# Optimization experiments

Hardware: AMD Instinct MI355X
Metric: run time of the kernel (lower is better)

## Reference

```python
"""One inference step of a hybrid diffusion / flow-matching backbone (context-as-prefix, adaLN).

Each of the DEPTH layers runs three token mixers in parallel on the same RMS-normalised,
adaLN-modulated input, all fed by ONE combined input projection:
  A) 2-D neighbourhood attention over the latent grid (8 heads x 64) with a learned per-head
     relative-position bias; latent queries additionally attend to ALL context keys in the same softmax.
  B) multi-scale pooling mixer (4 channel groups, centred mean windows 2/4/8/16, minus token).
  C) Conformer convolution module (GLU -> depthwise conv width 31 -> LayerNorm -> swish).
Each branch is projected to D_MODEL, merged with per-channel sigmoid gates (from the input), then one
output projection; gated residual; then a SwiGLU FFN sub-layer; one final RMSNorm.
Context tokens use c_ctx for modulation and only see context tokens; latent tokens use c.

Inputs:
  x_prompt (BATCH, SEQ, D_MODEL)        context tokens of new requests (group i)
  x_sample (DEC_BATCH, DEC_SEQ, D_MODEL) noisy latent tokens (group ii), grid width GRID_W
  cache_k, cache_v (DEC_BATCH, DEPTH, PAST_LEN, NA_HEADS, NA_HEAD_DIM) cached context keys / values
  c (DEC_BATCH, D_MODEL) conditioning vectors; c_ctx (D_MODEL,) learned context conditioning
  followed by the per-layer weights (stacked over DEPTH) and final_g.
Output tuple:
  (y_prompt (BATCH, SEQ, D_MODEL),
   y_sample (DEC_BATCH, DEC_SEQ, D_MODEL),
   new_k (BATCH, DEPTH, SEQ, NA_HEADS, NA_HEAD_DIM),
   new_v (BATCH, DEPTH, SEQ, NA_HEADS, NA_HEAD_DIM))
"""
import jax, jax.numpy as jnp
from jax import lax
import numpy as np

D_MODEL = 1024
BATCH = 16
SEQ = 256
DEPTH = 4
DEC_BATCH = 2
DEC_SEQ = 1024
PAST_LEN = 256

GRID_W = 64
NA_HEADS = 8
NA_HEAD_DIM = D_MODEL // 16
NA_WIDTH = NA_HEADS * NA_HEAD_DIM
NA_KH = 8
NA_KW = 16
POOL_WINDOWS = (2, 4, 8, 16)
POOL_GROUPS = 4
POOL_WIDTH = D_MODEL // 4
POOL_GROUP_DIM = POOL_WIDTH // POOL_GROUPS
CONV_WIDTH = D_MODEL // 4
CONV_K = 31
N_BRANCH = 3
N_IN = 3 * NA_WIDTH + POOL_WIDTH + 2 * CONV_WIDTH + N_BRANCH * D_MODEL
FFN_HIDDEN = ((8 * D_MODEL + 3 * 256 - 1) // (3 * 256)) * 256
N_MOD = 6
EPS = 1e-6
NEG_INF = -1e30


def _rmsnorm(x, g):
    xf = x.astype(jnp.float32)
    y = xf * lax.rsqrt(jnp.mean(xf * xf, axis=-1, keepdims=True) + EPS)
    return (y * g.astype(jnp.float32)).astype(x.dtype)


def _layernorm(x, g, b):
    xf = x.astype(jnp.float32)
    mu = jnp.mean(xf, axis=-1, keepdims=True)
    xc = xf - mu
    y = xc * lax.rsqrt(jnp.mean(xc * xc, axis=-1, keepdims=True) + EPS)
    return (y * g.astype(jnp.float32) + b.astype(jnp.float32)).astype(x.dtype)


def _modulation(cond, w_mod, b_mod):
    m = jax.nn.silu(cond) @ w_mod + b_mod
    return jnp.split(m[:, None, :], N_MOD, axis=-1)


def _split_in(u):
    B, L, _ = u.shape
    bounds = np.cumsum([NA_WIDTH, NA_WIDTH, NA_WIDTH, POOL_WIDTH, 2 * CONV_WIDTH]).tolist()
    q, k, v, p_in, c_in, g_in = jnp.split(u, bounds, axis=-1)
    shp = (B, L, NA_HEADS, NA_HEAD_DIM)
    return q.reshape(shp), k.reshape(shp), v.reshape(shp), p_in, c_in, g_in


def _context_attention(q, k, v):
    B, L, H, dh = q.shape
    s = jnp.einsum('bqhd,bkhd->bhqk', q, k).astype(jnp.float32) * (dh ** -0.5)
    p = jax.nn.softmax(s, axis=-1).astype(v.dtype)
    return jnp.einsum('bhqk,bkhd->bqhd', p, v).reshape(B, L, H * dh)


def _neighbourhood_attention(q, k, v, k_ctx, v_ctx, rpb):
    B, L, H, dh = q.shape
    rows = L // GRID_W
    kh = min(NA_KH, rows)
    r = jnp.arange(rows)
    row_start = jnp.clip(r - kh // 2, 0, rows - kh)
    row_idx = row_start[:, None] + jnp.arange(kh)[None, :]
    c = jnp.arange(GRID_W)
    col_start = jnp.clip(c - NA_KW // 2, 0, GRID_W - NA_KW)
    col_in = (c[None, :] >= col_start[:, None]) & (c[None, :] < col_start[:, None] + NA_KW)
    qg = q.reshape(B, rows, GRID_W, H, dh)
    kg = k.reshape(B, rows, GRID_W, H, dh)[:, row_idx]
    vg = v.reshape(B, rows, GRID_W, H, dh)[:, row_idx]
    scale = dh ** -0.5
    s_loc = jnp.einsum('brqhd,brjkhd->bhrqjk', qg, kg).astype(jnp.float32) * scale
    ri = (row_idx - r[:, None]) + NA_KH - 1
    ci = jnp.clip(c[None, :] - c[:, None], -(NA_KW - 1), NA_KW - 1) + NA_KW - 1
    bias = rpb[:, ri[:, None, :, None], ci[None, :, None, :]]
    s_loc = jnp.where(col_in[None, None, None, :, None, :],
                      s_loc + bias[None].astype(jnp.float32), NEG_INF)
    s_ctx = jnp.einsum('brqhd,bchd->bhrqc', qg, k_ctx).astype(jnp.float32) * scale
    n_loc = kh * GRID_W
    s = jnp.concatenate([s_loc.reshape(B, H, rows, GRID_W, n_loc), s_ctx], axis=-1)
    p = jax.nn.softmax(s, axis=-1)
    p_loc = p[..., :n_loc].reshape(B, H, rows, GRID_W, kh, GRID_W).astype(v.dtype)
    p_ctx = p[..., n_loc:].astype(v.dtype)
    o = (jnp.einsum('bhrqjk,brjkhd->brqhd', p_loc, vg)
         + jnp.einsum('bhrqc,bchd->brqhd', p_ctx, v_ctx))
    return o.reshape(B, L, H * dh)


def _pool_mixer(p_in, w_pool, pool_scale):
    B, L, C = p_in.shape
    pf = p_in.astype(jnp.float32)
    cs = jnp.concatenate([jnp.zeros((B, 1, C), jnp.float32), lax.cumsum(pf, axis=1)], axis=1)
    t = jnp.arange(L)
    outs = []
    for g, w in enumerate(POOL_WINDOWS):
        lo = jnp.clip(t - w // 2, 0, L)
        hi = jnp.clip(t - w // 2 + w, 0, L)
        seg = cs[:, :, g * POOL_GROUP_DIM:(g + 1) * POOL_GROUP_DIM]
        cnt = (hi - lo).astype(jnp.float32)[None, :, None]
        outs.append((seg[:, hi] - seg[:, lo]) / cnt)
    pooled = (jnp.concatenate(outs, axis=-1) - pf).astype(p_in.dtype)
    y = jnp.einsum('blgc,gcd->blgd', pooled.reshape(B, L, POOL_GROUPS, POOL_GROUP_DIM), w_pool)
    return y.reshape(B, L, POOL_WIDTH) * pool_scale


def _conv_mixer(c_in, w_dw, b_dw, conv_norm_g, conv_norm_b):
    a, g = jnp.split(c_in, 2, axis=-1)
    h = a * jax.nn.sigmoid(g)
    h = lax.conv_general_dilated(h, w_dw[:, None, :], window_strides=(1,),
                                 padding=[(CONV_K // 2, CONV_K // 2)],
                                 dimension_numbers=('NWC', 'WIO', 'NWC'),
                                 feature_group_count=CONV_WIDTH) + b_dw
    h = _layernorm(h, conv_norm_g, conv_norm_b)
    return jax.nn.silu(h)


def _layer(x, mod, k_ctx, v_ctx, norm1_g, norm2_g, w_in, b_gate, rpb, w_oa, w_pool, pool_scale,
           w_ob, w_dw, b_dw, conv_norm_g, conv_norm_b, w_oc, w_out, w_gu, w_down):
    shift1, scale1, gate1, shift2, scale2, gate2 = mod
    B, L, D = x.shape
    h = _rmsnorm(x, norm1_g) * (1 + scale1) + shift1
    u = h @ w_in
    q, k, v, p_in, c_in, g_in = _split_in(u)
    if k_ctx is None:
        y_a = _context_attention(q, k, v)
        kv_out = (k, v)
    else:
        y_a = _neighbourhood_attention(q, k, v, k_ctx, v_ctx, rpb)
        kv_out = None
    y_a = y_a @ w_oa
    y_b = _pool_mixer(p_in, w_pool, pool_scale) @ w_ob
    y_c = _conv_mixer(c_in, w_dw, b_dw, conv_norm_g, conv_norm_b) @ w_oc
    gates = jax.nn.sigmoid(g_in + b_gate).reshape(B, L, N_BRANCH, D)
    merged = gates[:, :, 0] * y_a + gates[:, :, 1] * y_b + gates[:, :, 2] * y_c
    x = x + gate1 * (merged @ w_out)
    h2 = _rmsnorm(x, norm2_g) * (1 + scale2) + shift2
    a, b = jnp.split(h2 @ w_gu, 2, axis=-1)
    x = x + gate2 * ((jax.nn.silu(a) * b) @ w_down)
    return x, kv_out


def setup_inputs(seed: int = 0) -> dict:
    key = jax.random.key(seed)
    ks = jax.random.split(key, 32)

    def nrm(k, shape, scale):
        return scale * jax.random.normal(k, shape, jnp.float32)

    D = D_MODEL
    kv_shape = (DEC_BATCH, DEPTH, PAST_LEN, NA_HEADS, NA_HEAD_DIM)
    return {
        "x_prompt": nrm(ks[0], (BATCH, SEQ, D), 1.0),
        "x_sample": nrm(ks[1], (DEC_BATCH, DEC_SEQ, D), 1.0),
        "cache_k": nrm(ks[2], kv_shape, 1.0),
        "cache_v": nrm(ks[3], kv_shape, 1.0),
        "c": nrm(ks[4], (DEC_BATCH, D), 1.0),
        "c_ctx": nrm(ks[5], (D,), 1.0),
        "w_mod": nrm(ks[6], (DEPTH, D, N_MOD * D), 0.5 * D ** -0.5),
        "b_mod": nrm(ks[7], (DEPTH, N_MOD * D), 0.02),
        "norm1_g": 1.0 + nrm(ks[8], (DEPTH, D), 0.05),
        "norm2_g": 1.0 + nrm(ks[9], (DEPTH, D), 0.05),
        "w_in": nrm(ks[10], (DEPTH, D, N_IN), D ** -0.5),
        "b_gate": nrm(ks[11], (DEPTH, N_BRANCH * D), 0.02),
        "rpb": nrm(ks[12], (DEPTH, NA_HEADS, 2 * NA_KH - 1, 2 * NA_KW - 1), 0.1),
        "w_oa": nrm(ks[13], (DEPTH, NA_WIDTH, D), NA_WIDTH ** -0.5),
        "w_pool": nrm(ks[14], (DEPTH, POOL_GROUPS, POOL_GROUP_DIM, POOL_GROUP_DIM), POOL_GROUP_DIM ** -0.5),
        "pool_scale": 1.0 + nrm(ks[15], (DEPTH, POOL_WIDTH), 0.05),
        "w_ob": nrm(ks[16], (DEPTH, POOL_WIDTH, D), POOL_WIDTH ** -0.5),
        "w_dw": nrm(ks[17], (DEPTH, CONV_K, CONV_WIDTH), CONV_K ** -0.5),
        "b_dw": nrm(ks[18], (DEPTH, CONV_WIDTH), 0.02),
        "conv_norm_g": 1.0 + nrm(ks[19], (DEPTH, CONV_WIDTH), 0.05),
        "conv_norm_b": nrm(ks[20], (DEPTH, CONV_WIDTH), 0.02),
        "w_oc": nrm(ks[21], (DEPTH, CONV_WIDTH, D), CONV_WIDTH ** -0.5),
        "w_out": nrm(ks[22], (DEPTH, D, D), D ** -0.5),
        "w_gu": nrm(ks[23], (DEPTH, D, 2 * FFN_HIDDEN), D ** -0.5),
        "w_down": nrm(ks[24], (DEPTH, FFN_HIDDEN, D), FFN_HIDDEN ** -0.5),
        "final_g": 1.0 + nrm(ks[25], (D,), 0.05),
    }


def reference(x_prompt, x_sample, cache_k, cache_v, c, c_ctx, w_mod, b_mod, norm1_g, norm2_g,
              w_in, b_gate, rpb, w_oa, w_pool, pool_scale, w_ob, w_dw, b_dw, conv_norm_g,
              conv_norm_b, w_oc, w_out, w_gu, w_down, final_g):
    xp = x_prompt
    xs = x_sample
    ks_out, vs_out = [], []
    for l in range(DEPTH):
        prm = dict(norm1_g=norm1_g[l], norm2_g=norm2_g[l], w_in=w_in[l], b_gate=b_gate[l],
                   rpb=rpb[l], w_oa=w_oa[l], w_pool=w_pool[l], pool_scale=pool_scale[l],
                   w_ob=w_ob[l], w_dw=w_dw[l], b_dw=b_dw[l], conv_norm_g=conv_norm_g[l],
                   conv_norm_b=conv_norm_b[l], w_oc=w_oc[l], w_out=w_out[l], w_gu=w_gu[l],
                   w_down=w_down[l])
        mod_ctx = _modulation(c_ctx[None, :], w_mod[l], b_mod[l])
        mod_lat = _modulation(c, w_mod[l], b_mod[l])
        xp, kv = _layer(xp, mod_ctx, None, None, **prm)
        xs, _ = _layer(xs, mod_lat, cache_k[:, l], cache_v[:, l], **prm)
        ks_out.append(kv[0])
        vs_out.append(kv[1])
    y_prompt = _rmsnorm(xp, final_g)
    y_sample = _rmsnorm(xs, final_g)
    new_k = jnp.stack(ks_out, axis=1)
    new_v = jnp.stack(vs_out, axis=1)
    return (y_prompt, y_sample, new_k, new_v)
```

## Files before the change

kernel.hip:

```cpp
#include <hip/hip_runtime.h>
#include <cstdio>
#include <cstdint>

#ifndef MK_PER_PHASE
#define MK_PER_PHASE 0
#endif

#ifndef MK_REPEAT
#define MK_REPEAT 0
#endif
#define MK_REPS(bit) ((MK_REPEAT >> (bit)) & 1 ? 2 : 1)
#ifndef MK_VAR
#define MK_VAR 0
#endif

constexpr int D = 1024, MP = 4096, MS = 2048, M = MP + MS, DEPTH = 4;
constexpr int NIN = 5376, FFN = 2816, NGU = 2 * FFN, NMOD = 6 * D;
constexpr int NAW = 512, PW = 256, CW = 256, CONVK = 31;
constexpr float EPS = 1e-6f;
constexpr float LOG2E = 1.4426950408889634f;
constexpr float QSCALE = 0.125f * LOG2E;

constexpr size_t MiB = 1u << 20;
constexpr size_t WS_CTL = 0, CTL_ZERO_BYTES = 5 * MiB / 4;
// ... 4 lines not shown
constexpr int CF_RSS = CF_C2 + DEPTH * 3 * NGU;
constexpr int CF_END = CF_RSS + 9 * M;
static_assert((size_t)CF_END * 4 <= CTL_ZERO_BYTES, "control region");
constexpr size_t WS_MODT = 2 * MiB;
constexpr size_t WS_WIN = 4 * MiB;
constexpr size_t WS_WGU = 46 * MiB;
constexpr size_t WS_WDN = 90 * MiB;
constexpr size_t WS_WBR = 112 * MiB;
constexpr size_t WS_WOUT = 120 * MiB;
constexpr size_t WS_X = 128 * MiB;
constexpr size_t WS_XG = 152 * MiB;
constexpr size_t WS_Q = 164 * MiB, WS_K = 170 * MiB;
constexpr size_t WS_VT = 176 * MiB;
constexpr size_t WS_KC = 182 * MiB;
constexpr size_t WS_VTC = 184 * MiB;
constexpr size_t WS_PIN = 186 * MiB;
constexpr size_t WS_CIN = 189 * MiB;
constexpr size_t WS_G = 195 * MiB;
constexpr size_t WS_ABR = 231 * MiB;
constexpr size_t WS_MF = 243 * MiB;
constexpr size_t WS_MB = 267 * MiB;
constexpr size_t WS_ACT = 279 * MiB;
constexpr size_t WS_END = 312 * MiB;
constexpr size_t VT_SAMPLE_OFF = (size_t)16 * 8 * 64 * 256;

constexpr size_t OUT_Y = 0, OUT_K = (size_t)M * D, OUT_V = OUT_K + (size_t)16 * DEPTH * 256 * 512;

#define GAS __attribute__((address_space(1)))
#define LAS __attribute__((address_space(3)))
typedef unsigned short bf16_t;
typedef short bf16x8 __attribute__((ext_vector_type(8)));
typedef float f32x4 __attribute__((ext_vector_type(4)));
typedef float f32x2 __attribute__((ext_vector_type(2)));
typedef float f32x16 __attribute__((ext_vector_type(16)));
typedef unsigned u32x4 __attribute__((ext_vector_type(4)));
typedef unsigned u32x2 __attribute__((ext_vector_type(2)));
typedef __bf16 bf16x2_t __attribute__((ext_vector_type(2)));
#define LDS_WAIT() asm volatile("s_waitcnt lgkmcnt(0)" ::: "memory")

__device__ __forceinline__ unsigned pk2(float lo, float hi) { f32x2 v = {lo, hi}; bf16x2_t b = __builtin_convertvector(v, bf16x2_t); return __builtin_bit_cast(unsigned, b); }
__device__ __forceinline__ u32x4 pk8(f32x4 a, f32x4 b) { u32x4 w; w.x = pk2(a[0], a[1]); w.y = pk2(a[2], a[3]); w.z = pk2(b[0], b[1]); w.w = pk2(b[2], b[3]); return w; }
__device__ __forceinline__ float bf_lo(unsigned w) { return __uint_as_float(w << 16); }
__device__ __forceinline__ float bf_hi(unsigned w) { return __uint_as_float(w & 0xffff0000u); }
__device__ __forceinline__ float sigmoidf_(float x) { return __builtin_amdgcn_rcpf(1.0f + __builtin_amdgcn_exp2f(-LOG2E * x)); }
__device__ __forceinline__ float wave_sum(float v) {
#pragma unroll
    for (int o = 1; o < 64; o <<= 1) v += __shfl_xor(v, o);
    return v;
}
__device__ __forceinline__ int pos_of_key(int t) { return (t & ~12) | ((t & 4) << 1) | ((t & 8) >> 1); }
__device__ __forceinline__ int mod_row_of_pm(int pm) { return pm < 16 ? 0 : 1 + ((pm - 16) >> 2); }

namespace pg8 {
constexpr int BM = 256, BK = 64, HALF = 128, HTB = HALF * BK * 2  , STAGE_BYTES = 8 * HTB, NXCD = 8, WGM = 4;
__host__ __device__ __forceinline__ int lds_byte(int r, int c) { return r * 128 + ((((c >> 3) ^ (r >> 1)) & 7) << 4) + (c & 7) * 2; }
__host__ __device__ __forceinline__ void stage_rc(int b, int& R, int& C) { R = b >> 7; C = (((b >> 4) ^ (R >> 1)) & 7) * 8; }
__host__ __device__ __forceinline__ int perm32(int rho) { const int n = rho >> 4, i = rho & 15; return 8 * (i >> 2) + 4 * n + (i & 3); }

struct Unit { int pm, pn, k0, nt, kind, half; };
struct Gemm { const bf16_t* A; const bf16_t* Bt; int lda, ldb; };

struct TileOrder {
    int nM, nN, nwg, G, c, nt;
    __device__ void init(int M_, int N_, int K_, int G_, int c_) { nM = M_ / BM; nN = N_ / BM; nwg = nM * nN; G = G_; c = c_; nt = K_ / BK; }
    __device__ bool next(int i, Unit& u) const {
        const long L = (long)i * G + c; if (L >= nwg) return false;
        int wgid = (int)L; { const int q = nwg / NXCD, r = nwg % NXCD, xcd = wgid % NXCD, off = wgid / NXCD; wgid = (xcd < r ? xcd * (q + 1) : r * (q + 1) + (xcd - r) * q) + off; }
        const int nig = WGM * nN, gid = wgid / nig, fm = gid * WGM, gsz = (nM - fm) < WGM ? (nM - fm) : WGM;
        u.pm = fm + ((wgid % nig) % gsz); u.pn = (wgid % nig) / gsz; u.k0 = 0; u.nt = nt; u.kind = 0; u.half = 0; return true;
    }
};
struct TileOrderGU {
    int nM, nN, nwg, nw, c, nt;
    __device__ void init(int M_, int N_, int K_, int nw_, int c_) { nM = M_ / BM; nN = N_ / BM; nwg = nM * nN; nw = nw_; c = c_; nt = K_ / BK; }
    __device__ __forceinline__ void done(const Unit&, int) const {}
    __device__ void tile_of(int L, Unit& u) const {
        const int wgid = (L % NXCD) * (nwg / NXCD) + L / NXCD;
        const int nig = 3 * nN, gid = wgid / nig, fm = gid * 3;
        u.pm = fm + ((wgid % nig) % 3); u.pn = (wgid % nig) / 3; u.k0 = 0; u.nt = nt; u.kind = 0;
    }
    __device__ bool next(int i, Unit& u) const {
        if (c >= nw || i > 2) return false;
        if (i < 2) { tile_of(i * nw + c, u); u.half = 0; return true; }
        const int j = c >> 3, per = (nwg - 2 * nw) / NXCD;
        if (j >= 2 * per) return false;
        tile_of(2 * nw + (j >> 1) * NXCD + (c & 7), u); u.half = 1 + (j & 1); return true;
    }
};

struct PanelOrder {
    int c, nseg, ka, na, kb, nb, kc, nc;
    __device__ bool next(int i, Unit& u) const {
        if (c >= 96 || i >= nseg) return false;
        const int T = (c & 7) * 12 + (c >> 3);
        u.pm = T >> 2; u.pn = T & 3; u.k0 = i == 0 ? ka : (i == 1 ? kb : kc); u.nt = i == 0 ? na : (i == 1 ? nb : nc); u.kind = i; u.half = 0; return true;
    }
};

template <class Epi, class Sched>
__device__ __forceinline__ void gemm_phase(LAS unsigned char* lds, const Gemm g, const Sched& S, const Epi& E) {
    int tid = threadIdx.x; asm volatile("" : "+v"(tid));
    const int wid = __builtin_amdgcn_readfirstlane(tid >> 6), lane = tid & 63, wr = wid >> 2, wc = wid & 3, fr = lane & 15, fq = lane >> 4;
    unsigned voffA[2], voffB[2];
#pragma unroll
    for (int i = 0; i < 2; ++i) { int R, C; stage_rc(tid * 16 + i * 8192, R, C); const int Rb = (R & ~31) + perm32(R & 31);
        voffA[i] = (unsigned)(R * g.lda + C) * 2u; voffB[i] = (unsigned)(Rb * g.ldb + C) * 2u; }
    const size_t kstep = (size_t)(BK * 2);
// ... 563 lines not shown
            if (!ok) { ar[i] = (u32x2){0u, 0u}; }
        }
#pragma unroll
        for (int g4 = 0; g4 < 5; ++g4) {
            const int s0 = 20 * c + 4 * g4;
            f32x4 tp[11];
#pragma unroll
            for (int q = 0; q < 11; ++q) tp[q] = *(const LAS f32x4*)(wl + (s0 + q) * CW + 4 * lane);
#pragma unroll
            for (int i = 0; i < 4; ++i) {
                const f32x4 a = up_bf4(ar[4 * g4 + i]), g = up_bf4(gr[4 * g4 + i]);
                f32x4 hh;
#pragma unroll
                for (int e = 0; e < 4; ++e) hh[e] = a[e] * sigmoidf_(g[e]);
#pragma unroll
                for (int tt = 0; tt < T; ++tt) acc[tt] += hh * tp[i - tt + 7];
            }
            asm volatile("" ::: "memory");
        }
    }
    const f32x4 lg = *(const f32x4*)(P.cng + 4 * lane), lb = *(const f32x4*)(P.cnb + 4 * lane);
    float s1[T], s2[T];
#pragma unroll
    for (int tt = 0; tt < T; ++tt) s1[tt] = (acc[tt][0] + acc[tt][1]) + (acc[tt][2] + acc[tt][3]);
#pragma unroll
    for (int o = 1; o < 64; o <<= 1)
#pragma unroll
        for (int tt = 0; tt < T; ++tt) s1[tt] += __shfl_xor(s1[tt], o);
#pragma unroll
    for (int tt = 0; tt < T; ++tt) { const float mu = s1[tt] * (1.0f / CW); acc[tt] = acc[tt] - mu; s2[tt] = (acc[tt][0] * acc[tt][0] + acc[tt][1] * acc[tt][1]) + (acc[tt][2] * acc[tt][2] + acc[tt][3] * acc[tt][3]); }
#pragma unroll
    for (int o = 1; o < 64; o <<= 1)
#pragma unroll
        for (int tt = 0; tt < T; ++tt) s2[tt] += __shfl_xor(s2[tt], o);
#pragma unroll
    for (int tt = 0; tt < T; ++tt) {
        const float rstd = 1.0f / sqrtf(s2[tt] * (1.0f / CW) + EPS);
        f32x4 y = acc[tt] * rstd * lg + lb;
#pragma unroll
        for (int e = 0; e < 4; ++e) y[e] = y[e] * sigmoidf_(y[e]);
        u32x2 o; o.x = pk2(y[0], y[1]); o.y = pk2(y[2], y[3]);
        *(u32x2*)(P.Abr + (size_t)(row0 + tt) * D + 768 + 4 * lane) = o;
    }
}

#define XB_TMO      128
#define XB_XCNT(j)  (256  + 64 * (j))
#define XB_XSUB(j)  (1280 + 64 * (j))
#define XB_XGEN(j)  (2304 + 64 * (j))
#define XB_TOP      3328
#define XB_TOPGEN   3392
#define XB_LCNT(j)  (3456 + 64 * (j))
#define XB_MISMATCH 4480
#define XCD_BAR_WORDS 4544
#define XB_SPIN_CAP (1u << 18)
__device__ __forceinline__ unsigned xb_ld(unsigned* p)              { return __hip_atomic_load(p, __ATOMIC_RELAXED, __HIP_MEMORY_SCOPE_AGENT); }
__device__ __forceinline__ unsigned xb_add(unsigned* p, unsigned v) { return __hip_atomic_fetch_add(p, v, __ATOMIC_RELAXED, __HIP_MEMORY_SCOPE_AGENT); }
__device__ __forceinline__ unsigned xb_xcc_id() { return (unsigned)__builtin_amdgcn_s_getreg((3 << 11) | 20) & 0xFu; }
#define XB_SPIN(cond, bar) do { unsigned _sp = 0; while (cond) { __builtin_amdgcn_s_sleep(1); \
    if ((++_sp & 255u) == 0u) { if (xb_ld(&(bar)[XB_TMO])) break; if (_sp > XB_SPIN_CAP) { atomicAdd(&(bar)[XB_TMO], 1u); break; } } } } while (0)
struct XcdBarrier { unsigned* bar; unsigned x; unsigned nloc, nx; };
#define XB_LOCAL_OK 0x80000000u
__device__ __forceinline__ XcdBarrier xcd_barrier_post(unsigned* bar) {
    XcdBarrier b; b.bar = bar; b.x = xb_xcc_id(); b.nloc = 0u; b.nx = 0u;
    asm volatile("" : "+s"(b.x));
    if (threadIdx.x == 0) {
        if (b.x != (blockIdx.x & 7u) || gridDim.x != 256u) { (void)xb_add(&bar[XB_MISMATCH], 1u); asm volatile("s_waitcnt vmcnt(0)" ::: "memory"); }
        (void)xb_add(&bar[XB_XCNT(b.x)], 1u);
    }
    return b;
}
__device__ __forceinline__ void xcd_barrier_complete(unsigned* bar, unsigned x, unsigned& nloc, unsigned& nx) {
    asm volatile("" : "+s"(bar));
    const unsigned G = gridDim.x * gridDim.y * gridDim.z;
    unsigned sum, cnt, mine, sp = 0u;
    for (;;) {
        sum = 0u; cnt = 0u; mine = 0u;
#pragma unroll
        for (unsigned j = 0; j < 16; ++j) { const unsigned c = xb_ld(&bar[XB_XCNT(j)]); sum += c; cnt += (c > 0u) ? 1u : 0u; mine = (j == x) ? c : mine; }
        if (sum == G) break;
        __builtin_amdgcn_s_sleep(1);
        if ((++sp & 255u) == 0u) { if (xb_ld(&bar[XB_TMO])) break; if (sp > XB_SPIN_CAP) { atomicAdd(&bar[XB_TMO], 1u); break; } }
    }
    nloc = mine > 0u ? mine : 1u; nx = cnt > 0u ? cnt : 1u;
}
__device__ __forceinline__ void xcd_barrier_t0(XcdBarrier& b) {
    {
        unsigned* bar = b.bar; asm volatile("" : "+s"(bar));
        unsigned bx_ = b.x; asm volatile("" : "+s"(bx_));
        __builtin_amdgcn_s_waitcnt(0);
        unsigned nloc = b.nloc, nx = b.nx;
        if (nloc == 0u) { xcd_barrier_complete(bar, bx_, nloc, nx); b.nloc = nloc; b.nx = nx | ((nloc == 32u && xb_ld(&bar[XB_MISMATCH]) == 0u) ? XB_LOCAL_OK : 0u); }
        nx &= ~XB_LOCAL_OK;
        const unsigned old = xb_add(&bar[XB_XSUB(bx_)], 1u);
        const unsigned gen = old / nloc;
        if (old + 1u == (gen + 1u) * nloc) {
            __builtin_amdgcn_fence(__ATOMIC_RELEASE, "agent");
            asm volatile("s_waitcnt vmcnt(0)" ::: "memory");
            const unsigned og = xb_add(&bar[XB_TOP], 1u);
            const unsigned tg = og / nx;
            if (og + 1u == (tg + 1u) * nx) xb_add(&bar[XB_TOPGEN], 1u);
            else XB_SPIN(xb_ld(&bar[XB_TOPGEN]) == tg, bar);
            __builtin_amdgcn_fence(__ATOMIC_ACQUIRE, "agent");
            xb_add(&bar[XB_XGEN(bx_)], 1u);
            asm volatile("s_waitcnt vmcnt(0)" ::: "memory");
        } else {
            XB_SPIN(xb_ld(&bar[XB_XGEN(bx_)]) == gen, bar);
            __builtin_amdgcn_fence(__ATOMIC_ACQUIRE, "agent");
            asm volatile("s_waitcnt vmcnt(0)" ::: "memory");
        }
    }
}
__device__ __forceinline__ void xcd_barrier(XcdBarrier& b) {
    asm volatile("s_waitcnt vmcnt(0)" ::: "memory");
    __syncthreads();
    if (threadIdx.x == 0) xcd_barrier_t0(b);
    b.nloc = __builtin_amdgcn_readfirstlane(b.nloc); b.nx = __builtin_amdgcn_readfirstlane(b.nx);
    __syncthreads();
}
__device__ __forceinline__ void xcd_local_barrier(XcdBarrier& b, unsigned k  ) {
    asm volatile("s_waitcnt vmcnt(0)" ::: "memory");
    __syncthreads();
    if (threadIdx.x == 0) {
        if (b.nx & XB_LOCAL_OK) {
            __builtin_amdgcn_s_waitcnt(0);
            unsigned* lb = b.bar; asm volatile("" : "+s"(lb));
            unsigned lx = b.x; asm volatile("" : "+s"(lx));
            unsigned* c = &lb[XB_LCNT(lx)];
            const unsigned target = k * 32u;
            (void)xb_add(c, 1u);
            XB_SPIN(xb_ld(c) < target, lb);
            __builtin_amdgcn_fence(__ATOMIC_ACQUIRE, "agent");
            asm volatile("s_waitcnt vmcnt(0)" ::: "memory");
        } else xcd_barrier_t0(b);
    }
    b.nloc = __builtin_amdgcn_readfirstlane(b.nloc); b.nx = __builtin_amdgcn_readfirstlane(b.nx);
    __syncthreads();
}

constexpr int TP_PITCH = 65, TP_BYTES = 64 * TP_PITCH * 4;
template <bool WITH_C, bool GU_PERM>
__device__ __forceinline__ void transpose_item(const float* W, int N, bf16_t* WT, int ldt, int kcol0, LAS float* scr, int item, int lane,
                                               const float* shraw  , const float* shb  , float* csum  ) {
    const int nblk = N / 64, kb = item / nblk, nb = item % nblk, k0 = 64 * kb, n0 = 64 * nb;
    {
        const int r4 = lane >> 4, c4 = lane & 15;
        f32x4 v[16];
#pragma unroll
        for (int i = 0; i < 16; ++i) v[i] = __builtin_nontemporal_load((const f32x4*)(W + (size_t)(k0 + 4 * i + r4) * N + n0 + 4 * c4));
#pragma unroll
        for (int i = 0; i < 16; ++i) { LAS float* p = scr + (4 * i + r4) * TP_PITCH + 4 * c4; p[0] = v[i][0]; p[1] = v[i][1]; p[2] = v[i][2]; p[3] = v[i][3]; }
    }
    const int c = lane & 7, nn = lane >> 3;
    f32x4 sh[3][2];
    if (WITH_C) {
#pragma unroll
        for (int r = 0; r < 3; ++r)
#pragma unroll
            for (int h = 0; h < 2; ++h) sh[r][h] = *(const f32x4*)(shraw + (size_t)r * NMOD + k0 + 8 * c + 4 * h) + *(const f32x4*)(shb + k0 + 8 * c + 4 * h);
    }
    LDS_WAIT(); asm volatile("" ::: "memory");
#pragma unroll
    for (int j = 0; j < 8; ++j) {
        const int n = 8 * j + nn; const LAS float* s = scr + (8 * c) * TP_PITCH + n;
        float w[8];
#pragma unroll
        for (int q = 0; q < 8; ++q) w[q] = s[q * TP_PITCH];
        u32x4 o; o.x = pk2(w[0], w[1]); o.y = pk2(w[2], w[3]); o.z = pk2(w[4], w[5]); o.w = pk2(w[6], w[7]);
        int nrow = n0 + n;
        if (GU_PERM) nrow = nrow < FFN ? ((nrow >> 7) * 256 + (nrow & 127)) : (((nrow - FFN) >> 7) * 256 + 128 + ((nrow - FFN) & 127));
        *(u32x4*)(WT + (size_t)nrow * ldt + kcol0 + k0 + 8 * c) = o;
        if (WITH_C) {
            float d0 = 0.f, d1 = 0.f, d2 = 0.f;
#pragma unroll
            for (int q = 0; q < 8; ++q) { d0 += sh[0][q >> 2][q & 3] * w[q]; d1 += sh[1][q >> 2][q & 3] * w[q]; d2 += sh[2][q >> 2][q & 3] * w[q]; }
#pragma unroll
            for (int x = 1; x < 8; x <<= 1) { d0 += __shfl_xor(d0, x); d1 += __shfl_xor(d1, x); d2 += __shfl_xor(d2, x); }
            if (c == 0) { atomicAdd(csum + n0 + n, d0); atomicAdd(csum + N + n0 + n, d1); atomicAdd(csum + 2 * N + n0 + n, d2); }
        }
    }
    LDS_WAIT(); asm volatile("" ::: "memory");
}

constexpr int NWAVES = 8;
constexpr int I_IN = 16 * (NIN / 64), I_GU = 16 * (NGU / 64), I_DN = (FFN / 64) * 16, I_OUT = 16 * 16, I_OA = 8 * 16, I_OC = 4 * 16;
constexpr int I_LAYER = I_IN + I_GU + I_DN + I_OUT + I_OA + I_OC;
#ifndef MK_TAIL
#define MK_TAIL I_LAYER
#endif
constexpr int I_TAIL = MK_TAIL, I_HEAD = I_LAYER - I_TAIL;
constexpr int I_MIX = (I_TAIL >= 512) ? 512 : 0;
#ifndef MK_BG1
#define MK_BG1 1536
#endif
constexpr int I_BG1 = MK_BG1;
static_assert(I_HEAD + I_BG1 <= I_LAYER - I_MIX, "background split");
#define TRANSPOSE_LAYER_ITEM(l_, r0_, scr_, lane_) do { const int tl_ = (l_); int tr_ = (r0_); \
        const float* shraw1_ = MODRAW + (size_t)(tl_ * 3) * NMOD; const float* shraw2_ = MODRAW + (size_t)(tl_ * 3) * NMOD + 3 * D; \
        if (tr_ < I_IN) { transpose_item<true, false>(w_in + (size_t)tl_ * D * NIN, NIN, WIN + (size_t)tl_ * NIN * D, D, 0, scr_, tr_, lane_, shraw1_, b_mod + (size_t)tl_ * NMOD, C1 + (size_t)(tl_ * 3) * NIN); break; } tr_ -= I_IN; \
        if (tr_ < I_GU) { transpose_item<true, true>(w_gu + (size_t)tl_ * D * NGU, NGU, WGU + (size_t)tl_ * NGU * D, D, 0, scr_, tr_, lane_, shraw2_, b_mod + (size_t)tl_ * NMOD + 3 * D, C2 + (size_t)(tl_ * 3) * NGU); break; } tr_ -= I_GU; \
        if (tr_ < I_DN) { transpose_item<false, false>(w_down + (size_t)tl_ * FFN * D, D, WDN + (size_t)tl_ * D * FFN, FFN, 0, scr_, tr_, lane_, nullptr, nullptr, nullptr); break; } tr_ -= I_DN; \
        if (tr_ < I_OUT) { transpose_item<false, false>(w_out + (size_t)tl_ * D * D, D, WOUT + (size_t)tl_ * D * D, D, 0, scr_, tr_, lane_, nullptr, nullptr, nullptr); break; } tr_ -= I_OUT; \
        if (tr_ < I_OA) { transpose_item<false, false>(w_oa + (size_t)tl_ * NAW * D, D, WBR + (size_t)tl_ * D * D, D, 0, scr_, tr_, lane_, nullptr, nullptr, nullptr); break; } tr_ -= I_OA; \
        transpose_item<false, false>(w_oc + (size_t)tl_ * CW * D, D, WBR + (size_t)tl_ * D * D, D, 768, scr_, tr_, lane_, nullptr, nullptr, nullptr); } while (0)
constexpr int LDS_BYTES = 163840;
static_assert(8 * TP_BYTES <= LDS_BYTES, "LDS map");
constexpr int NPHASE = 2 + 6 * DEPTH + 1;

struct Args {
    const float* in[26]; float* out; unsigned char* ws; int ph_lo, ph_hi;
};

__global__ void __launch_bounds__(NWAVES * 64, 2) fwd_kernel(Args args) {
    extern __shared__ __attribute__((aligned(16))) unsigned char lds_raw[];
    LAS unsigned char* lds = (LAS unsigned char*)lds_raw;
    const int tid = threadIdx.x, lane = tid & 63, wave = __builtin_amdgcn_readfirstlane(tid >> 6);
    const int G = gridDim.x, bx = blockIdx.x;
    const int vcu = (G % 8 == 0) ? (bx % 8) * (G / 8) + bx / 8 : bx;
    const int gw = vcu * NWAVES + wave, NGW = G * NWAVES;
    typedef const Args __attribute__((address_space(4))) * ArgsP;
    ArgsP KAP = (ArgsP)__builtin_amdgcn_kernarg_segment_ptr();
#define PHASE_PTRS() asm volatile("" : "+s"(KAP))
#define WSB (KAP->ws)
#define ctlf ((float*)(WSB + WS_CTL))
#define x_prompt (KAP->in[0])
#define x_sample (KAP->in[1])
#define cache_k (KAP->in[2])
#define cache_v (KAP->in[3])
#define cvec (KAP->in[4])
#define c_ctx (KAP->in[5])
#define w_mod (KAP->in[6])
#define b_mod (KAP->in[7])
#define norm1_g (KAP->in[8])
#define norm2_g (KAP->in[9])
#define w_in (KAP->in[10])
#define b_gate (KAP->in[11])
#define rpb (KAP->in[12])
#define w_oa (KAP->in[13])
#define w_pool (KAP->in[14])
#define pool_scale (KAP->in[15])
#define w_ob (KAP->in[16])
#define w_dw (KAP->in[17])
#define b_dw (KAP->in[18])
#define conv_norm_g (KAP->in[19])
#define conv_norm_b (KAP->in[20])
#define w_oc (KAP->in[21])
#define w_out (KAP->in[22])
#define w_gu (KAP->in[23])
#define w_down (KAP->in[24])
#define final_g (KAP->in[25])
#define MODRAW (ctlf + CF_MODRAW)
#define C1 (ctlf + CF_C1)
#define C2 (ctlf + CF_C2)
#define RSS (ctlf + CF_RSS)
#define MODT ((float*)(WSB + WS_MODT))
#define WIN ((bf16_t*)(WSB + WS_WIN))
#define WGU ((bf16_t*)(WSB + WS_WGU))
#define WDN ((bf16_t*)(WSB + WS_WDN))
#define WBR ((bf16_t*)(WSB + WS_WBR))
#define WOUT ((bf16_t*)(WSB + WS_WOUT))
#define X ((float*)(WSB + WS_X))
#define XG ((bf16_t*)(WSB + WS_XG))
#define Qb ((bf16_t*)(WSB + WS_Q))
#define Kb ((bf16_t*)(WSB + WS_K))
#define VT ((bf16_t*)(WSB + WS_VT))
#define KC ((bf16_t*)(WSB + WS_KC))
#define VTC ((bf16_t*)(WSB + WS_VTC))
#define PIN ((bf16_t*)(WSB + WS_PIN))
#define CIN ((bf16_t*)(WSB + WS_CIN))
#define GT ((bf16_t*)(WSB + WS_G))
#define ABR ((bf16_t*)(WSB + WS_ABR))
#define MF ((float*)(WSB + WS_MF))
#define MB ((bf16_t*)(WSB + WS_MB))
#define ACT ((bf16_t*)(WSB + WS_ACT))

#if !MK_PER_PHASE
    XcdBarrier bar = xcd_barrier_post((unsigned*)(args.ws + WS_CTL) + CW_BAR);
#define GRID_BAR() xcd_barrier(bar)
#define LOCAL_BAR(k) xcd_local_barrier(bar, (unsigned)(k))
#else
#define GRID_BAR() do {} while (0)
#define LOCAL_BAR(k) do {} while (0)
#endif
    const int lo = args.ph_lo, hi = args.ph_hi;
#define IN(k) (lo <= (k) && (k) < hi)
#define SEAM(k) do { if (IN(k) && IN((k) + 1)) GRID_BAR(); } while (0)
#define SEAML(k, n) do { if (IN(k) && IN((k) + 1)) LOCAL_BAR(n); } while (0)

    for (int rep_ = 0; rep_ < MK_REPS(4); ++rep_) { if (rep_) GRID_BAR();
    float* MODRAW_W = rep_ ? MF : MODRAW; float* C1_W = rep_ ? MF + DEPTH * 3 * NMOD : C1; float* C2_W = rep_ ? MF + DEPTH * 3 * (NMOD + NIN) : C2;
    if (IN(0)) { PHASE_PTRS();
        LAS float* sil = (LAS float*)lds; LAS float* red = (LAS float*)(lds + 16384);
        for (int i = tid; i < 3 * D; i += NWAVES * 64) { const float s = i < D ? c_ctx[i] : cvec[i - D]; sil[i] = s * sigmoidf_(s); }
        __syncthreads();
        for (int it = vcu; it < DEPTH * 24 * 8; it += G) {
            const int l = it / 192, rem = it % 192, nc = rem >> 3, kq = rem & 7, k0 = kq * 128 + wave * 16, n0 = nc * 256 + 4 * lane;
            const float* wp = w_mod + ((size_t)l * D + k0) * NMOD + n0;
            f32x4 w[16];
#pragma unroll
            for (int kk = 0; kk < 16; ++kk) w[kk] = __builtin_nontemporal_load((const f32x4*)(wp + (size_t)kk * NMOD));
            f32x4 a0 = {0.f, 0.f, 0.f, 0.f}, a1 = a0, a2 = a0;
#pragma unroll
            for (int kk = 0; kk < 16; ++kk) { a0 += sil[k0 + kk] * w[kk]; a1 += sil[D + k0 + kk] * w[kk]; a2 += sil[2 * D + k0 + kk] * w[kk]; }
#pragma unroll
            for (int e = 0; e < 4; ++e) { red[(wave * 12 + e) * 64 + lane] = a0[e]; red[(wave * 12 + 4 + e) * 64 + lane] = a1[e]; red[(wave * 12 + 8 + e) * 64 + lane] = a2[e]; }
            __syncthreads();
            for (int o = tid; o < 12 * 64; o += NWAVES * 64) {
                float s = 0.f;
#pragma unroll
                for (int ww = 0; ww < 8; ++ww) s += red[ww * 768 + o];
                const int q = o >> 6, ln = o & 63, r = q >> 2, e = q & 3;
                atomicAdd(MODRAW_W + (size_t)(l * 3 + r) * NMOD + nc * 256 + 4 * ln + e, s);
            }
            __syncthreads();
        }
    }
    SEAM(0);

    if (IN(1)) { PHASE_PTRS();
        LAS float* scr = (LAS float*)(lds + wave * TP_BYTES);
        constexpr int I_T = I_LAYER + (DEPTH - 1) * I_HEAD;
        constexpr int I_OB = DEPTH * 16 * 4 * 8;
        constexpr int I_X = M;
        constexpr int I_KC = DEPTH * 2 * 256;
        constexpr int I_VC = DEPTH * 2 * 8 * 4;
        constexpr int I_MT = DEPTH * 3 * 6 * 4;
        constexpr int I_ALL = I_T + I_OB + I_X + I_KC + I_VC + I_MT;
        for (int it0 = gw; it0 < I_ALL; it0 += NGW) {
            int it = it0;
            if (it < I_T) {
                if (it < I_LAYER) TRANSPOSE_LAYER_ITEM(0, it, scr, lane);
                else if constexpr (I_HEAD > 0) { const int q = it - I_LAYER; TRANSPOSE_LAYER_ITEM(1 + q / I_HEAD, q % I_HEAD, scr, lane); }
                continue;
            }
            it -= I_T;
            if (it < I_OB) {
                const int l = it / 512, rem = it % 512, nch = rem >> 5, g = (rem >> 3) & 3, cc = rem & 7, n = nch * 64 + lane;
                float a[8];
#pragma unroll
                for (int c = 0; c < 8; ++c) a[c] = 0.f;
// ... 74 lines not shown
        const float* modt_l = MODT + (size_t)l * 3 * 6 * D;
        for (int rep_ = 0; rep_ < MK_REPS(0); ++rep_) { if (rep_) GRID_BAR();
        if (IN(p0)) { PHASE_PTRS();
            pg8::Gemm g{XG, WIN + (size_t)l * NIN * D, D, D};
            pg8::TileOrder S; S.init(M, NIN, D, G, bx);
            EpiIn E{RSS + (size_t)(2 * l) * M, C1 + (size_t)(l * 3) * NIN, b_gate + (size_t)l * 3072, Qb, Kb, VT, PIN, CIN, GT,
                    args.out + OUT_K + (size_t)l * 256 * 512, args.out + OUT_V + (size_t)l * 256 * 512};
            pg8::gemm_phase<EpiIn, pg8::TileOrder>(lds, g, S, E);
        }
        }
        SEAM(p0);
        for (int rep_ = 0; rep_ < MK_REPS(1); ++rep_) { if (rep_) GRID_BAR();
        if (IN(p0 + 1)) { PHASE_PTRS();
            AttnPtrs AP{Qb, Kb, VT, KC + (size_t)l * 2 * 256 * 512, VTC + (size_t)l * 2 * 8 * 64 * 256, ABR};
            PcPtrs PP{PIN, CIN, w_dw + (size_t)l * CONVK * CW, b_dw + (size_t)l * CW, conv_norm_g + (size_t)l * CW, conv_norm_b + (size_t)l * CW, ABR};
            int lane_p = lane; asm volatile("" : "+v"(lane_p));
            if (vcu < 128) {
                LAS float* rpl = (LAS float*)(lds + 1024); LAS float* parts = (LAS float*)(lds + 16384);
                LAS unsigned char* kl = lds + 53248; LAS unsigned char* vl = kl + PA_K_BYTES;
                const float* rpb_l = rpb + (size_t)l * 8 * 15 * 31;
                for (int i = wave * 64 + lane_p; i < 8 * 15 * 31; i += NWAVES * 64) rpl[i] = rpb_l[i] * LOG2E;
                if (!(rep_ && MK_VAR == 1)) attn_sample_block(AP, kl, vl, rpl, parts, vcu, wave, lane_p);
                { const int pu = vcu * NWAVES + wave; if (pu < 768 && !(rep_ && (MK_VAR == 4 || MK_VAR == 5))) pool_unit(PP, pu, lane_p); }
            } else {
                LAS float* wl = (LAS float*)lds; LAS unsigned char* kl = lds + 49152; LAS unsigned char* vl = kl + PA_K_BYTES;
                const int bh = vcu - 128;
                for (int i = wave * 64 + lane_p; i < 47 * CW / 4; i += NWAVES * 64) { const int j = i / (CW / 4) - 7;
                    *(LAS f32x4*)(wl + 4 * i) = (j >= 0 && j < CONVK) ? *(const f32x4*)(PP.wdw + 4 * (i - 7 * (CW / 4))) : (f32x4){0.f, 0.f, 0.f, 0.f}; }
                { StageRegs R; attn_stage_load(R, AP.K + (size_t)((bh >> 3) * 256) * NAW + (bh & 7) * 64, AP.Vt + (size_t)(bh * 64) * 256, 256, 256, wave * 64 + lane_p); attn_stage_store(R, 256, kl, vl, wave * 64 + lane_p); }
                LDS_WAIT(); __syncthreads();
                if (!(rep_ && (MK_VAR == 2 || MK_VAR == 5))) attn_prompt_lds(AP, kl, vl, bh, wave, lane_p);
                { const int it = bh * NWAVES + wave;
                    if (it < 768) { if (!(rep_ && (MK_VAR == 3 || MK_VAR == 5))) conv_unit(PP, wl, it, lane_p); } }
                if (I_MIX > 0 && bh >= 96 && l + 1 < DEPTH && !rep_) {
                    __syncthreads();
                    LAS float* scr = (LAS float*)(lds + wave * TP_BYTES);
#pragma unroll 1
                    for (int r = I_LAYER - I_MIX + (bh - 96) * NWAVES + wave; r < I_LAYER; r += 32 * NWAVES) TRANSPOSE_LAYER_ITEM(l + 1, r, scr, lane_p);
                    LDS_WAIT();
                }
            }
            __syncthreads();
        }
        }
        SEAM(p0 + 1);
        const int t192 = (bx & 7) * 32 + (bx >> 3), pm192 = t192 >> 3, pn192 = t192 & 7;
        const bool has192 = (G == 256);
        for (int rep_ = 0; rep_ < MK_REPS(2); ++rep_) { if (rep_) GRID_BAR();
        if (IN(p0 + 2)) { PHASE_PTRS();
            EpiBranch192 E{GT, MB};
            if (has192) g192::gemm<EpiBranch192>(lds, ABR, D, WBR + (size_t)l * D * D, D, pm192, pn192, 16, E);
        }
        }
        SEAML(p0 + 2, 3 * l + 1);
        for (int rep_ = 0; rep_ < MK_REPS(5); ++rep_) { if (rep_) GRID_BAR();
        if (IN(p0 + 3)) { PHASE_PTRS();
            EpiRes192 E{rep_ ? MF : X, rep_ ? ACT : XG, modt_l + 2 * D, modt_l + 3 * D, rep_ ? (float*)ABR : RSS + (size_t)(2 * l + 1) * M};
            if (has192) g192::gemm<EpiRes192>(lds, MB, D, WOUT + (size_t)l * D * D, D, pm192, pn192, 16, E);
        }
        }
        SEAML(p0 + 3, 3 * l + 2);
        for (int rep_ = 0; rep_ < MK_REPS(3); ++rep_) { if (rep_) GRID_BAR();
        if (IN(p0 + 4)) { PHASE_PTRS();
            pg8::Gemm g{XG, WGU + (size_t)l * NGU * D, D, D};
            const bool bg = (I_TAIL > 0 && l + 1 < DEPTH && G == 256);
            const int nw = bg ? 232 : 256;
            pg8::TileOrderGU S; S.init(M, NGU, D, nw, bx);
            EpiGU E{RSS + (size_t)(2 * l + 1) * M, C2 + (size_t)(l * 3) * NGU, ACT};
            pg8::gemm_phase<EpiGU, pg8::TileOrderGU>(lds, g, S, E);
            if (bg && bx >= 128) {
                int lane_b = lane; asm volatile("" : "+v"(lane_b));
                LAS float* scr = (LAS float*)(lds + wave * TP_BYTES);
                const bool conv_only = bx >= nw;
                const int r0 = conv_only ? I_HEAD + (bx - 232) * NWAVES + wave : I_HEAD + I_BG1 + (bx - 128) * NWAVES + wave;
                const int r1 = conv_only ? I_HEAD + I_BG1 : I_LAYER - I_MIX, rs = conv_only ? 24 * NWAVES : 104 * NWAVES;
#pragma unroll 1
                for (int r = r0; r < r1; r += rs) TRANSPOSE_LAYER_ITEM(l + 1, r, scr, lane_b);
                LDS_WAIT(); __syncthreads();
            }
        }
        }
        SEAML(p0 + 4, 3 * l + 3);
        for (int rep_ = 0; rep_ < MK_REPS(6); ++rep_) { if (rep_) GRID_BAR();
        if (IN(p0 + 5)) { PHASE_PTRS();
            EpiRes192 E{rep_ ? MF : X, rep_ ? MB : XG, modt_l + 5 * D, MODT + (size_t)((l + 1) % DEPTH) * 3 * 6 * D, rep_ ? (float*)ABR : RSS + (size_t)(2 * l + 2) * M};
            if (has192) g192::gemm<EpiRes192>(lds, ACT, FFN, WDN + (size_t)l * D * FFN, FFN, pm192, pn192, FFN / 64, E);
        }
        }
        SEAM(p0 + 5);
    }
    if (IN(NPHASE - 1)) { PHASE_PTRS();
        for (int row = gw; row < M; row += NGW) {
            const float rinv = 1.0f / sqrtf(RSS[(size_t)8 * M + row] * (1.0f / D) + EPS);
#pragma unroll
            for (int j = 0; j < 4; ++j) {
                const int col = 256 * j + 4 * lane;
                const f32x4 v = *(const f32x4*)(X + (size_t)row * D + col) * rinv * *(const f32x4*)(final_g + col);
                __builtin_nontemporal_store(v, (f32x4*)(args.out + OUT_Y + (size_t)row * D + col));
            }
        }
    }
#undef IN
#undef PHASE_PTRS
#undef WSB
#undef ctlf
#undef x_prompt
#undef x_sample
#undef cache_k
#undef cache_v
#undef cvec
#undef c_ctx
#undef w_mod
#undef b_mod
#undef norm1_g
#undef norm2_g
#undef w_in
#undef b_gate
#undef rpb
#undef w_oa
#undef w_pool
#undef pool_scale
#undef w_ob
#undef w_dw
#undef b_dw
#undef conv_norm_g
#undef conv_norm_b
#undef w_oc
#undef w_out
#undef w_gu
#undef w_down
#undef final_g
#undef MODRAW
#undef C1
#undef C2
#undef RSS
#undef MODT
#undef WIN
#undef WGU
#undef WDN
#undef WBR
#undef WOUT
#undef X
#undef XG
#undef Qb
#undef Kb
// ... 37 lines not shown
```

Baseline: 1.266 ms.

## Replace per-layer grid barrier with XCD-local barrier gated by converter tickets

The full grid barrier after the down-projection phase becomes an XCD-local barrier. The only cross-XCD dependency, the next layer's transposed w_in weights written by 24 converter workgroups, is covered by a global ticket counter those workgroups bump after write-through (sc1) stores. The final RMSNorm loop is remapped so each XCD handles its own contiguous block of rows. The GEMM tile-group width WGM also changes from 4 to 3. This trades the cost of a global barrier for a more fragile ordering that relies on the row-to-XCD mapping and on the ticket protocol being correct.

Measured after the change: 1.251 ms. About the same (-1.2%).

```diff
diff --git a/kernel.hip b/kernel.hip
--- a/kernel.hip
+++ b/kernel.hip
@@ -80,7 +80,7 @@
 __device__ __forceinline__ int mod_row_of_pm(int pm) { return pm < 16 ? 0 : 1 + ((pm - 16) >> 2); }
 
 namespace pg8 {
-constexpr int BM = 256, BK = 64, HALF = 128, HTB = HALF * BK * 2  , STAGE_BYTES = 8 * HTB, NXCD = 8, WGM = 4;
+constexpr int BM = 256, BK = 64, HALF = 128, HTB = HALF * BK * 2  , STAGE_BYTES = 8 * HTB, NXCD = 8, WGM = 3;
 __host__ __device__ __forceinline__ int lds_byte(int r, int c) { return r * 128 + ((((c >> 3) ^ (r >> 1)) & 7) << 4) + (c & 7) * 2; }
 __host__ __device__ __forceinline__ void stage_rc(int b, int& R, int& C) { R = b >> 7; C = (((b >> 4) ^ (R >> 1)) & 7) * 8; }
 __host__ __device__ __forceinline__ int perm32(int rho) { const int n = rho >> 4, i = rho & 15; return 8 * (i >> 2) + 4 * n + (i & 3); }
@@ -750,7 +750,8 @@
 #define XB_TOPGEN   3392
 #define XB_LCNT(j)  (3456 + 64 * (j))
 #define XB_MISMATCH 4480
-#define XCD_BAR_WORDS 4544
+#define XB_CONV     4544
+#define XCD_BAR_WORDS 4608
 #define XB_SPIN_CAP (1u << 18)
 __device__ __forceinline__ unsigned xb_ld(unsigned* p)              { return __hip_atomic_load(p, __ATOMIC_RELAXED, __HIP_MEMORY_SCOPE_AGENT); }
 __device__ __forceinline__ unsigned xb_add(unsigned* p, unsigned v) { return __hip_atomic_fetch_add(p, v, __ATOMIC_RELAXED, __HIP_MEMORY_SCOPE_AGENT); }
@@ -816,7 +817,7 @@
     b.nloc = __builtin_amdgcn_readfirstlane(b.nloc); b.nx = __builtin_amdgcn_readfirstlane(b.nx);
     __syncthreads();
 }
-__device__ __forceinline__ void xcd_local_barrier(XcdBarrier& b, unsigned k  ) {
+__device__ __forceinline__ void xcd_local_barrier(XcdBarrier& b, unsigned k  , unsigned conv_need = 0u  ) {
     asm volatile("s_waitcnt vmcnt(0)" ::: "memory");
     __syncthreads();
     if (threadIdx.x == 0) {
@@ -828,6 +829,7 @@
             const unsigned target = k * 32u;
             (void)xb_add(c, 1u);
             XB_SPIN(xb_ld(c) < target, lb);
+            if (conv_need) XB_SPIN(xb_ld(&lb[XB_CONV]) < conv_need, lb);
             __builtin_amdgcn_fence(__ATOMIC_ACQUIRE, "agent");
             asm volatile("s_waitcnt vmcnt(0)" ::: "memory");
         } else xcd_barrier_t0(b);
@@ -837,8 +839,9 @@
 }
 
 constexpr int TP_PITCH = 65, TP_BYTES = 64 * TP_PITCH * 4;
-template <bool WITH_C, bool GU_PERM>
-__device__ __forceinline__ void transpose_item(const float* W, int N, bf16_t* WT, int ldt, int kcol0, LAS float* scr, int item, int lane,
+__device__ __forceinline__ void st16_wt(void* p, u32x4 v) { asm volatile("global_store_dwordx4 %0, %1, off sc1\n\ts_nop 1" :: "v"(p), "v"(v) : "memory"); }
+template <bool WITH_C, bool GU_PERM, bool WT = false>
+__device__ __forceinline__ void transpose_item(const float* W, int N, bf16_t* WTp, int ldt, int kcol0, LAS float* scr, int item, int lane,
                                                const float* shraw  , const float* shb  , float* csum  ) {
     const int nblk = N / 64, kb = item / nblk, nb = item % nblk, k0 = 64 * kb, n0 = 64 * nb;
     {
@@ -867,7 +870,7 @@
         u32x4 o; o.x = pk2(w[0], w[1]); o.y = pk2(w[2], w[3]); o.z = pk2(w[4], w[5]); o.w = pk2(w[6], w[7]);
         int nrow = n0 + n;
         if (GU_PERM) nrow = nrow < FFN ? ((nrow >> 7) * 256 + (nrow & 127)) : (((nrow - FFN) >> 7) * 256 + 128 + ((nrow - FFN) & 127));
-        *(u32x4*)(WT + (size_t)nrow * ldt + kcol0 + k0 + 8 * c) = o;
+        if (WT) st16_wt(WTp + (size_t)nrow * ldt + kcol0 + k0 + 8 * c, o); else *(u32x4*)(WTp + (size_t)nrow * ldt + kcol0 + k0 + 8 * c) = o;
         if (WITH_C) {
             float d0 = 0.f, d1 = 0.f, d2 = 0.f;
 #pragma unroll
@@ -893,9 +896,10 @@
 #endif
 constexpr int I_BG1 = MK_BG1;
 static_assert(I_HEAD + I_BG1 <= I_LAYER - I_MIX, "background split");
+static_assert(I_HEAD == 0 && I_IN <= I_BG1, "every w_in item of the next layer belongs to the 24 converter workgroups (their tickets gate the XCD-local seam before the next in-projection)");
 #define TRANSPOSE_LAYER_ITEM(l_, r0_, scr_, lane_) do { const int tl_ = (l_); int tr_ = (r0_); \
         const float* shraw1_ = MODRAW + (size_t)(tl_ * 3) * NMOD; const float* shraw2_ = MODRAW + (size_t)(tl_ * 3) * NMOD + 3 * D; \
-        if (tr_ < I_IN) { transpose_item<true, false>(w_in + (size_t)tl_ * D * NIN, NIN, WIN + (size_t)tl_ * NIN * D, D, 0, scr_, tr_, lane_, shraw1_, b_mod + (size_t)tl_ * NMOD, C1 + (size_t)(tl_ * 3) * NIN); break; } tr_ -= I_IN; \
+        if (tr_ < I_IN) { transpose_item<true, false, true>(w_in + (size_t)tl_ * D * NIN, NIN, WIN + (size_t)tl_ * NIN * D, D, 0, scr_, tr_, lane_, shraw1_, b_mod + (size_t)tl_ * NMOD, C1 + (size_t)(tl_ * 3) * NIN); break; } tr_ -= I_IN; \
         if (tr_ < I_GU) { transpose_item<true, true>(w_gu + (size_t)tl_ * D * NGU, NGU, WGU + (size_t)tl_ * NGU * D, D, 0, scr_, tr_, lane_, shraw2_, b_mod + (size_t)tl_ * NMOD + 3 * D, C2 + (size_t)(tl_ * 3) * NGU); break; } tr_ -= I_GU; \
         if (tr_ < I_DN) { transpose_item<false, false>(w_down + (size_t)tl_ * FFN * D, D, WDN + (size_t)tl_ * D * FFN, FFN, 0, scr_, tr_, lane_, nullptr, nullptr, nullptr); break; } tr_ -= I_DN; \
         if (tr_ < I_OUT) { transpose_item<false, false>(w_out + (size_t)tl_ * D * D, D, WOUT + (size_t)tl_ * D * D, D, 0, scr_, tr_, lane_, nullptr, nullptr, nullptr); break; } tr_ -= I_OUT; \
@@ -975,15 +979,15 @@
 #if !MK_PER_PHASE
     XcdBarrier bar = xcd_barrier_post((unsigned*)(args.ws + WS_CTL) + CW_BAR);
 #define GRID_BAR() xcd_barrier(bar)
-#define LOCAL_BAR(k) xcd_local_barrier(bar, (unsigned)(k))
+#define LOCAL_BAR(k, cn) xcd_local_barrier(bar, (unsigned)(k), (unsigned)(cn))
 #else
 #define GRID_BAR() do {} while (0)
-#define LOCAL_BAR(k) do {} while (0)
+#define LOCAL_BAR(k, cn) do {} while (0)
 #endif
     const int lo = args.ph_lo, hi = args.ph_hi;
 #define IN(k) (lo <= (k) && (k) < hi)
 #define SEAM(k) do { if (IN(k) && IN((k) + 1)) GRID_BAR(); } while (0)
-#define SEAML(k, n) do { if (IN(k) && IN((k) + 1)) LOCAL_BAR(n); } while (0)
+#define SEAML(k, n, cn) do { if (IN(k) && IN((k) + 1)) LOCAL_BAR(n, cn); } while (0)
 
     for (int rep_ = 0; rep_ < MK_REPS(4); ++rep_) { if (rep_) GRID_BAR();
     float* MODRAW_W = rep_ ? MF : MODRAW; float* C1_W = rep_ ? MF + DEPTH * 3 * NMOD : C1; float* C2_W = rep_ ? MF + DEPTH * 3 * (NMOD + NIN) : C2;
@@ -1164,14 +1168,14 @@
             if (has192) g192::gemm<EpiBranch192>(lds, ABR, D, WBR + (size_t)l * D * D, D, pm192, pn192, 16, E);
         }
         }
-        SEAML(p0 + 2, 3 * l + 1);
+        SEAML(p0 + 2, 4 * l + 1, 0);
         for (int rep_ = 0; rep_ < MK_REPS(5); ++rep_) { if (rep_) GRID_BAR();
         if (IN(p0 + 3)) { PHASE_PTRS();
             EpiRes192 E{rep_ ? MF : X, rep_ ? ACT : XG, modt_l + 2 * D, modt_l + 3 * D, rep_ ? (float*)ABR : RSS + (size_t)(2 * l + 1) * M};
             if (has192) g192::gemm<EpiRes192>(lds, MB, D, WOUT + (size_t)l * D * D, D, pm192, pn192, 16, E);
         }
         }
-        SEAML(p0 + 3, 3 * l + 2);
+        SEAML(p0 + 3, 4 * l + 2, 0);
         for (int rep_ = 0; rep_ < MK_REPS(3); ++rep_) { if (rep_) GRID_BAR();
         if (IN(p0 + 4)) { PHASE_PTRS();
             pg8::Gemm g{XG, WGU + (size_t)l * NGU * D, D, D};
@@ -1188,21 +1192,23 @@
                 const int r1 = conv_only ? I_HEAD + I_BG1 : I_LAYER - I_MIX, rs = conv_only ? 24 * NWAVES : 104 * NWAVES;
 #pragma unroll 1
                 for (int r = r0; r < r1; r += rs) TRANSPOSE_LAYER_ITEM(l + 1, r, scr, lane_b);
-                LDS_WAIT(); __syncthreads();
-            }
-        }
-        }
-        SEAML(p0 + 4, 3 * l + 3);
+                LDS_WAIT(); asm volatile("s_waitcnt vmcnt(0)" ::: "memory"); __syncthreads();
+                if (conv_only && tid == 0) (void)xb_add((unsigned*)(WSB + WS_CTL) + CW_BAR + XB_CONV, 1u);
+            }
+        }
+        }
+        SEAML(p0 + 4, 4 * l + 3, 0);
         for (int rep_ = 0; rep_ < MK_REPS(6); ++rep_) { if (rep_) GRID_BAR();
         if (IN(p0 + 5)) { PHASE_PTRS();
             EpiRes192 E{rep_ ? MF : X, rep_ ? MB : XG, modt_l + 5 * D, MODT + (size_t)((l + 1) % DEPTH) * 3 * 6 * D, rep_ ? (float*)ABR : RSS + (size_t)(2 * l + 2) * M};
             if (has192) g192::gemm<EpiRes192>(lds, ACT, FFN, WDN + (size_t)l * D * FFN, FFN, pm192, pn192, FFN / 64, E);
         }
         }
-        SEAM(p0 + 5);
+        SEAML(p0 + 5, 4 * l + 4, (l + 1 < DEPTH) ? 24 * (l + 1) : 0);
     }
     if (IN(NPHASE - 1)) { PHASE_PTRS();
-        for (int row = gw; row < M; row += NGW) {
+        for (int row0 = (bx >> 3) * NWAVES + wave; row0 < M / 8; row0 += (G >> 3) * NWAVES) {
+            const int row = (bx & 7) * (M / 8) + row0;
             const float rinv = 1.0f / sqrtf(RSS[(size_t)8 * M + row] * (1.0f / D) + EPS);
 #pragma unroll
             for (int j = 0; j < 4; ++j) {
```
